# Kernel tuning notes

Measured on AMD Instinct MI355X. Metric: run time of the kernel, lower is better.

## Reference

```python
import math
import jax, jax.numpy as jnp
from jax import lax
import numpy as np

D_MODEL = 1024
BATCH = 2
SEQ = 8192
DEPTH = 2

GRID_W = 64
CTX_LEN = 256

DN_HEADS = 4
DN_DK = 128
DN_DV = 256
DN_QKW = DN_HEADS * DN_DK
DN_VW = DN_HEADS * DN_DV
DN_CONV_CH = 2 * DN_QKW + DN_VW
CONV_W = 5
RET_HEADS = 4
RET_DK = 128
RET_DV = 256
RET_QKW = RET_HEADS * RET_DK
RET_VW = RET_HEADS * RET_DV
ROPE_BASE = 10000.0
HG_HEADS = 8
HG_DK = 128
HG_DV = 128
HG_KW = HG_HEADS * HG_DK
HG_VW = HG_HEADS * HG_DV

N_BRANCH = 3
BRANCH_W = 1024
CHUNK = 64
HG_CHUNK = 32
NORM_EPS = 1e-6

SPLIT_SIZES = (DN_CONV_CH, DN_VW, 2 * DN_HEADS, 2 * DN_HEADS,
               RET_QKW, RET_QKW, RET_VW, RET_VW,
               HG_KW, 2 * HG_KW, HG_VW, HG_VW,
               N_BRANCH * D_MODEL)
IN_WIDTH = sum(SPLIT_SIZES)


def rms_norm(x, w):
    xf = x.astype(jnp.float32)
    y = xf * lax.rsqrt(jnp.mean(xf * xf, axis=-1, keepdims=True) + NORM_EPS)
    return (y * w.astype(jnp.float32)).astype(x.dtype)


def l2norm(x):
    return x * lax.rsqrt(jnp.sum(x * x, axis=-1, keepdims=True) + NORM_EPS)


def short_conv(x, w):
    pad = CONV_W // 2
    return lax.conv_general_dilated(x, w[:, None, :].astype(x.dtype), window_strides=(1,),
                                    padding=[(pad, pad)], dimension_numbers=('NWC', 'WIO', 'NWC'),
                                    feature_group_count=x.shape[-1])


def axial_rotary(x, row, col):
    half = x.shape[-1] // 2
    inv = ROPE_BASE ** (-jnp.arange(0, half, 2, dtype=jnp.float32) / half)
    ang = jnp.concatenate([row[:, None] * inv, col[:, None] * inv], axis=-1)[:, None, :]
    cos, sin = jnp.cos(ang), jnp.sin(ang)
    x1, x2 = x[..., 0::2], x[..., 1::2]
    return jnp.stack([x1 * cos - x2 * sin, x1 * sin + x2 * cos], axis=-1).reshape(x.shape)


def _heads(t, n_heads):
    B, T, _ = t.shape
    return t.reshape(B, T, n_heads, -1).transpose(0, 2, 1, 3)


def _chunks(t, c):
    B, H, T = t.shape[:3]
    return jnp.moveaxis(t.reshape(B, H, T // c, c, *t.shape[3:]), 2, 0)


def _unchunk(o):
    n, B, H, c, d = o.shape
    return jnp.moveaxis(o, 0, 2).reshape(B, H, n * c, d)


def gated_delta_scan(q, k, v, g, beta, s0):
    dk = q.shape[-1]
    qc, kc, vc, gc, bc = [_chunks(t, CHUNK) for t in (q, k, v, g, beta)]
    gcum = jnp.cumsum(gc, axis=-1)
    idx = jnp.arange(CHUNK)
    tril = idx[:, None] >= idx[None, :]
    strict = idx[:, None] > idx[None, :]
    dec = jnp.exp(jnp.where(tril, gcum[..., :, None] - gcum[..., None, :], -jnp.inf))
    kb = kc * bc[..., None]
    lower = jnp.where(strict, jnp.einsum('nbhid,nbhjd->nbhij', kb, kc) * dec, 0.0)
    a_mat = lower + jnp.eye(CHUNK, dtype=lower.dtype)
    rhs = jnp.concatenate([kb * jnp.exp(gcum)[..., None], vc * bc[..., None]], axis=-1)
    sol = lax.linalg.triangular_solve(a_mat, rhs, left_side=True, lower=True)
    w, u = sol[..., :dk], sol[..., dk:]
    attn = jnp.einsum('nbhid,nbhjd->nbhij', qc, kc) * dec
    qd = qc * jnp.exp(gcum)[..., None]
    kd = kc * jnp.exp(gcum[..., -1:] - gcum)[..., None]
    gl = jnp.exp(gcum[..., -1])

    def step(S, inp):
        wi, ui, ai, qi, ki, gi = inp
        vn = ui - jnp.einsum('bhid,bhdv->bhiv', wi, S)
        o = jnp.einsum('bhid,bhdv->bhiv', qi, S) + jnp.einsum('bhij,bhjv->bhiv', ai, vn)
        S = S * gi[..., None, None] + jnp.einsum('bhjd,bhjv->bhdv', ki, vn)
        return S, o

    S, o = lax.scan(step, s0, (w, u, attn, qd, kd, gl))
    return _unchunk(o), S


def retention_scan(q, k, v, g, s0):
    qc, kc, vc, gc = [_chunks(t, CHUNK) for t in (q, k, v, g)]
    gcum = jnp.cumsum(gc, axis=-1)
    idx = jnp.arange(CHUNK)
    tril = idx[:, None] >= idx[None, :]

    def step(S, inp):
        qi, ki, vi, gi = inp
        dec = jnp.exp(jnp.where(tril, gi[..., :, None] - gi[..., None, :], -jnp.inf))
        attn = jnp.einsum('bhid,bhjd->bhij', qi, ki) * dec
        o = (jnp.einsum('bhij,bhjv->bhiv', attn, vi)
             + jnp.einsum('bhid,bhdv->bhiv', qi * jnp.exp(gi)[..., None], S))
        S = (S * jnp.exp(gi[..., -1])[..., None, None]
             + jnp.einsum('bhjd,bhjv->bhdv', ki * jnp.exp(gi[..., -1:] - gi)[..., None], vi))
        return S, o

    S, o = lax.scan(step, s0, (qc, kc, vc, gcum))
    return _unchunk(o), S


def hgrn2_scan(q, k, v, g, s0):
    qc, kc, vc, gc = [_chunks(t, HG_CHUNK) for t in (q, k, v, g)]
    gcum = jnp.cumsum(gc, axis=-2)
    idx = jnp.arange(HG_CHUNK)
    tril = (idx[:, None] >= idx[None, :])[:, :, None]

    def step(S, inp):
        qi, ki, vi, gi = inp
        rel = jnp.exp(jnp.where(tril, gi[..., :, None, :] - gi[..., None, :, :], -jnp.inf))
        attn = jnp.einsum('bhid,bhjd,bhijd->bhij', qi, ki, rel)
        o = (jnp.einsum('bhij,bhjv->bhiv', attn, vi)
             + jnp.einsum('bhid,bhdv->bhiv', qi * jnp.exp(gi), S))
        S = (S * jnp.exp(gi[..., -1, :])[..., :, None]
             + jnp.einsum('bhjd,bhjv->bhdv', ki * jnp.exp(gi[..., -1:, :] - gi), vi))
        return S, o

    S, o = lax.scan(step, s0, (qc, kc, vc, gcum))
    return _unchunk(o), S


def bidirectional(scan_fn, ctx_args, lat_args, s0):
    flip = lambda t: jnp.flip(t, axis=2)
    (cf, cb), (lf, lb) = ctx_args, lat_args
    o_cf, s_f = scan_fn(*cf, s0)
    o_cb, s_b = scan_fn(*map(flip, cb), s0)
    o_lf, _ = scan_fn(*lf, s_f)
    o_lb, _ = scan_fn(*map(flip, lb), s_b)
    return o_cf + flip(o_cb), o_lf + flip(o_lb)


def mixer_inputs(h, w_in, conv_w, dn_a_log, dn_dt_bias, ret_log_gamma, hg_lower, rot):
    f32 = jnp.float32
    B, T, _ = h.shape
    p = jnp.einsum('btd,de->bte', h, w_in)
    bounds = np.cumsum(SPLIT_SIZES)[:-1].tolist()
    (dn_qkv, dn_gate, dn_a, dn_b, r_q, r_k, r_v, r_gate,
     hg_q, hg_f, hg_i, hg_gate, merge) = jnp.split(p, bounds, axis=-1)

    qkv = jax.nn.silu(short_conv(dn_qkv, conv_w)).astype(f32)
    q, k, v = jnp.split(qkv, [DN_QKW, 2 * DN_QKW], axis=-1)
    q = l2norm(_heads(q, DN_HEADS)) * DN_DK ** -0.5
    k = l2norm(_heads(k, DN_HEADS))
    v = _heads(v, DN_HEADS)
    a = dn_a.astype(f32).reshape(B, T, 2, DN_HEADS).transpose(2, 0, 3, 1)
    b = dn_b.astype(f32).reshape(B, T, 2, DN_HEADS).transpose(2, 0, 3, 1)
    g = (-jnp.exp(dn_a_log.astype(f32))[:, None, :, None]
         * jax.nn.softplus(a + dn_dt_bias.astype(f32)[:, None, :, None]))
    beta = jax.nn.sigmoid(b)
    dn = tuple((q, k, v, g[d], beta[d]) for d in range(2))

    rq = r_q.astype(f32).reshape(B, T, RET_HEADS, RET_DK)
    rk = r_k.astype(f32).reshape(B, T, RET_HEADS, RET_DK)
    if rot is not None:
        rq, rk = axial_rotary(rq, *rot), axial_rotary(rk, *rot)
    rq = rq.transpose(0, 2, 1, 3)
    rk = rk.transpose(0, 2, 1, 3) * RET_DK ** -0.5
    rv = _heads(r_v, RET_HEADS).astype(f32)
    lam = jnp.broadcast_to(ret_log_gamma[:, None, :, None], (2, B, RET_HEADS, T))
    ret = tuple((rq, rk, rv, lam[d]) for d in range(2))

    hq = jax.nn.silu(_heads(hg_q, HG_HEADS).astype(f32))
    hi = _heads(hg_i, HG_HEADS).astype(f32)
    f = jax.nn.sigmoid(hg_f.astype(f32).reshape(B, T, 2, HG_KW))
    f = hg_lower + (1.0 - hg_lower) * f
    f = f.reshape(B, T, 2, HG_HEADS, HG_DK).transpose(2, 0, 3, 1, 4)
    hg = tuple((hq, 1.0 - f[d], hi, jnp.log(f[d])) for d in range(2))

    return dn, ret, hg, (dn_gate, r_gate, hg_gate), merge


def branch_out(o, gate, norm_w):
    B, H, T, dv = o.shape
    o = rms_norm(o.transpose(0, 2, 1, 3), norm_w).reshape(B, T, H * dv)
    return o.astype(gate.dtype) * jax.nn.silu(gate)


def merge_branches(branches, merge, w_branch, w_out):
    B, T, _ = merge.shape
    gates = jax.nn.sigmoid(merge.reshape(B, T, N_BRANCH, D_MODEL))
    y = jnp.einsum('btw,wd->btd', branches[0], w_branch[0]) * gates[:, :, 0]
    for i in range(1, N_BRANCH):
        y = y + jnp.einsum('btw,wd->btd', branches[i], w_branch[i]) * gates[:, :, i]
    return jnp.einsum('btd,de->bte', y, w_out)


def setup_inputs(seed: int = 0) -> dict:
    key = jax.random.key(seed)
    ks = jax.random.split(key, 20)
    f32 = jnp.float32
    nrm = lambda k, shape, s: jax.random.normal(k, shape, f32) * s
    x = nrm(ks[0], (BATCH, SEQ, D_MODEL), 1.0)
    c = nrm(ks[1], (BATCH, D_MODEL), 1.0)
    ctx = nrm(ks[2], (BATCH, CTX_LEN, D_MODEL), 1.0)
    c_ctx = nrm(ks[3], (D_MODEL,), 1.0)
    norm_w = 1.0 + nrm(ks[4], (DEPTH, D_MODEL), 0.02)
    ada_w = nrm(ks[5], (DEPTH, D_MODEL, 3 * D_MODEL), 0.5 * D_MODEL ** -0.5)
    ada_b = nrm(ks[6], (DEPTH, 3 * D_MODEL), 0.02)
    w_in = nrm(ks[7], (DEPTH, D_MODEL, IN_WIDTH), D_MODEL ** -0.5)
    dn_conv = nrm(ks[8], (DEPTH, CONV_W, DN_CONV_CH), CONV_W ** -0.5)
    dn_a_log = jnp.log(jax.random.uniform(ks[9], (DEPTH, 2, DN_HEADS), f32, 1.0, 16.0))
    dt = jnp.exp(jax.random.uniform(ks[10], (DEPTH, 2, DN_HEADS), f32, math.log(1e-3), math.log(1e-1)))
    dn_dt_bias = dt + jnp.log(-jnp.expm1(-dt))
    dn_norm_w = 1.0 + nrm(ks[11], (DEPTH, DN_DV), 0.02)
    gamma_logit = jnp.log(2.0 ** (5.0 + jnp.arange(RET_HEADS, dtype=f32)) - 1.0)
    ret_decay = gamma_logit + nrm(ks[12], (DEPTH, 2, RET_HEADS), 0.01)
    ret_norm_w = 1.0 + nrm(ks[13], (DEPTH, RET_DV), 0.02)
    hg_lb = nrm(ks[14], (DEPTH, 2, HG_KW), 0.1)
    hg_norm_w = 1.0 + nrm(ks[15], (DEPTH, HG_DV), 0.02)
    w_branch = nrm(ks[16], (DEPTH, N_BRANCH, BRANCH_W, D_MODEL), BRANCH_W ** -0.5)
    w_out = nrm(ks[17], (DEPTH, D_MODEL, D_MODEL), D_MODEL ** -0.5)
    final_norm_w = 1.0 + nrm(ks[18], (D_MODEL,), 0.02)
    return {"x": x, "c": c, "ctx": ctx, "c_ctx": c_ctx, "norm_w": norm_w, "ada_w": ada_w,
            "ada_b": ada_b, "w_in": w_in, "dn_conv": dn_conv, "dn_a_log": dn_a_log,
            "dn_dt_bias": dn_dt_bias, "dn_norm_w": dn_norm_w, "ret_decay": ret_decay,
            "ret_norm_w": ret_norm_w, "hg_lb": hg_lb, "hg_norm_w": hg_norm_w,
            "w_branch": w_branch, "w_out": w_out, "final_norm_w": final_norm_w}


def reference(x, c, ctx, c_ctx, norm_w, ada_w, ada_b, w_in, dn_conv, dn_a_log, dn_dt_bias, dn_norm_w,
              ret_decay, ret_norm_w, hg_lb, hg_norm_w, w_branch, w_out, final_norm_w):
    f32 = jnp.float32
    B, n_tok, _ = x.shape
    rows = n_tok // GRID_W
    row = jnp.repeat(jnp.arange(rows, dtype=f32), GRID_W)
    col = jnp.tile(jnp.arange(GRID_W, dtype=f32), rows)
# ... rest of the reference not shown
```

## Files before the change

kernel.hip:

```cpp
#include <hip/hip_runtime.h>
#include <hip/hip_cooperative_groups.h>
#include <cstdio>
namespace cg = cooperative_groups;

#ifndef ONE_LAUNCH
#define ONE_LAUNCH 1
#endif
#ifndef ONLY_Q
#define ONLY_Q -1
#endif
#define QSEL(n) (ONLY_Q < 0 || ONLY_Q == (n))

typedef unsigned short u16;
using bf16x8 = __attribute__((ext_vector_type(8))) short;
using bf16x4 = __attribute__((ext_vector_type(4))) short;
using f32x4 = __attribute__((ext_vector_type(4))) float;
#define DI __device__ __forceinline__

constexpr int T_LAT = 16384, T_ALL = 16896, NCH = 264;
constexpr int WROWS = 18448;
constexpr int W_BR = 14352, W_OUT = 17424;
constexpr size_t al(size_t x) { return (x + 255) & ~(size_t)255; }
constexpr size_t SZ_WT = (size_t)WROWS * 1024 * 2;
constexpr size_t SZ_TOK1K = (size_t)T_ALL * 1024 * 2;
constexpr size_t OFF_WT = 0;
constexpr size_t OFF_H = OFF_WT + al(SZ_WT);
constexpr size_t OFF_MOD = OFF_H + al(SZ_TOK1K);
constexpr size_t OFF_ROT = OFF_MOD + al(2 * 3 * 3072 * 4);
constexpr size_t OFF_GB = OFF_ROT + al(128 * 32 * 2 * 4);
constexpr size_t OFF_CTX1 = OFF_GB + al((size_t)T_ALL * 16 * 4);
constexpr size_t OFF_HALO = OFF_CTX1 + al(512 * 1024 * 4);
constexpr size_t OFF_DNSC = OFF_HALO + al((size_t)NCH * 4 * 2048 * 2);
constexpr size_t OFF_HGDEC = OFF_DNSC + al((size_t)NCH * 4 * 2 * 192 * 4);
constexpr size_t OFF_BAR = OFF_HGDEC + al((size_t)NCH * 8 * 2 * 128 * 4);
constexpr size_t OFF_A = OFF_BAR + 4096;
constexpr size_t OFF_B = OFF_A + 4 * SZ_TOK1K;
constexpr size_t OFF_C = OFF_B + SZ_TOK1K;
constexpr size_t OFF_D = OFF_C + SZ_TOK1K;
constexpr size_t OFF_E = OFF_D + 2 * SZ_TOK1K;
constexpr size_t WS_TOTAL = OFF_E + 3 * SZ_TOK1K;
static_assert(WS_TOTAL <= 470286336ull, "workspace too large");

constexpr int SMEM_BYTES = 72960;

struct Params {
  const float *x, *c, *ctx, *c_ctx, *norm_w, *ada_w, *ada_b, *w_in, *dn_conv, *dn_a_log, *dn_dt_bias, *dn_norm_w,
      *ret_decay, *ret_norm_w, *hg_lb, *hg_norm_w, *w_branch, *w_out, *final_norm_w;
  float* out;
  char* ws;
  int ph_lo, ph_hi;
};

DI int laneid_v() { int t; asm volatile("v_mbcnt_lo_u32_b32 %0, -1, 0\n\tv_mbcnt_hi_u32_b32 %0, -1, %0" : "=v"(t)); return t; }
#define tidx() (WV * 64 + laneid_v())
DI u16 f2bf(float f) { unsigned u = __float_as_uint(f); u += 0x7fffu + ((u >> 16) & 1u); return (u16)(u >> 16); }
DI float bf2f(u16 h) { return __uint_as_float(((unsigned)h) << 16); }
DI unsigned pack2(float a, float b) { return (unsigned)f2bf(a) | ((unsigned)f2bf(b) << 16); }
DI float sigm(float x) { return 1.f / (1.f + __expf(-x)); }
DI float silu(float x) { return x / (1.f + __expf(-x)); }
DI float wsum(float v) {
#pragma unroll
  for (int o = 32; o > 0; o >>= 1) v += __shfl_xor(v, o, 64);
  return v;
}
DI f32x4 mfma16(bf16x8 a, bf16x8 b, f32x4 c) { return __builtin_amdgcn_mfma_f32_16x16x32_bf16(a, b, c, 0, 0, 0); }
DI bf16x8 pack8(f32x4 lo, f32x4 hi) {
  bf16x8 r;
  r[0] = (short)f2bf(lo[0]); r[1] = (short)f2bf(lo[1]); r[2] = (short)f2bf(lo[2]); r[3] = (short)f2bf(lo[3]);
  r[4] = (short)f2bf(hi[0]); r[5] = (short)f2bf(hi[1]); r[6] = (short)f2bf(hi[2]); r[7] = (short)f2bf(hi[3]);
  return r;
}
DI bf16x8 ld_perm(const char* rowp, int c0) {
  bf16x4 lo = *(const bf16x4*)(rowp + c0 * 2);
  bf16x4 hi = *(const bf16x4*)(rowp + c0 * 2 + 32);
  bf16x8 r;
  r[0] = lo[0]; r[1] = lo[1]; r[2] = lo[2]; r[3] = lo[3]; r[4] = hi[0]; r[5] = hi[1]; r[6] = hi[2]; r[7] = hi[3];
  return r;
}

DI int swz(int row, int ch) { return row * 128 + ((ch ^ (row & 7)) << 4); }

DI void gemm_kloop(const u16* __restrict__ A, const u16* __restrict__ W, f32x4 (&acc)[4][4], char* smem, const int WV) {
  const int tid = tidx(), lane = tid & 63, wid = tid >> 6, wn = wid >> 1, wt = wid & 1;
  const int fr = lane & 15, fq = lane >> 4;
  uint4 ra[4], rw[4];
  const int lrow = tid >> 3, lch = tid & 7;
  const u16* Ap = A + (size_t)lrow * 1024 + lch * 8;
  const u16* Wp = W + (size_t)lrow * 1024 + lch * 8;
#pragma unroll
  for (int i = 0; i < 4; i++) {
    ra[i] = *(const uint4*)(Ap + (size_t)i * 32 * 1024);
    rw[i] = *(const uint4*)(Wp + (size_t)i * 32 * 1024);
  }
#pragma unroll
  for (int i = 0; i < 4; i++) {
    *(uint4*)(smem + swz(lrow + i * 32, lch)) = rw[i];
    *(uint4*)(smem + 16384 + swz(lrow + i * 32, lch)) = ra[i];
  }
  __syncthreads();
  for (int kt = 0; kt < 16; kt++) {
    if (kt < 15) {
#pragma unroll
      for (int i = 0; i < 4; i++) {
        ra[i] = *(const uint4*)(Ap + (size_t)i * 32 * 1024 + (kt + 1) * 64);
        rw[i] = *(const uint4*)(Wp + (size_t)i * 32 * 1024 + (kt + 1) * 64);
      }
    }
    const char* sW = smem + (kt & 1) * 32768;
    const char* sA = sW + 16384;
#pragma unroll
    for (int ks = 0; ks < 2; ks++) {
      bf16x8 fw[4], fa[4];
#pragma unroll
      for (int i = 0; i < 4; i++) {
        fw[i] = *(const bf16x8*)(sW + swz(wn * 64 + i * 16 + fr, ks * 4 + fq));
        fa[i] = *(const bf16x8*)(sA + swz(wt * 64 + i * 16 + fr, ks * 4 + fq));
      }
#pragma unroll
      for (int ni = 0; ni < 4; ni++)
#pragma unroll
        for (int ti = 0; ti < 4; ti++) acc[ni][ti] = mfma16(fw[ni], fa[ti], acc[ni][ti]);
    }
    if (kt < 15) {
      char* dW = smem + ((kt + 1) & 1) * 32768;
#pragma unroll
      for (int i = 0; i < 4; i++) {
        *(uint4*)(dW + swz(lrow + i * 32, lch)) = rw[i];
        *(uint4*)(dW + 16384 + swz(lrow + i * 32, lch)) = ra[i];
      }
    }
    __syncthreads();
  }
}

enum { EPI_HG = 0, EPI_DNRET = 1, EPI_GATE = 2, EPI_OUT = 3 };

template <int EPI>
DI void gemm_tile(const Params& p, int l, int rt, int nti, char* smem) {
  const int WV = p.ph_hi;
  const int tid = tidx(), lane = tid & 63, wid = tid >> 6, wn = wid >> 1, wt = wid & 1;
  const int fr = lane & 15, fq = lane >> 4;
  const int row0 = rt * 128;
  const u16* WT = (const u16*)(p.ws + OFF_WT);
  const u16* A;
  int wrow, n0, mixer = 0;
  if (EPI == EPI_HG) { A = (const u16*)(p.ws + OFF_H); n0 = nti * 128; wrow = 6160 + n0; }
  else if (EPI == EPI_DNRET) { A = (const u16*)(p.ws + OFF_H); mixer = nti >> 4; n0 = (nti & 15) * 128; wrow = (mixer ? 3088 : 0) + n0; }
  else if (EPI == EPI_GATE) { A = (const u16*)(p.ws + OFF_H); mixer = nti >> 3; n0 = (nti & 7) * 128; wrow = (mixer == 0 ? 2048 : (mixer == 1 ? 5136 : 10256)) + n0; }
  else { A = (const u16*)(p.ws + OFF_B); n0 = nti * 128; wrow = W_OUT + n0; }
  f32x4 acc[4][4];
#pragma unroll
  for (int i = 0; i < 4; i++)
#pragma unroll
    for (int j = 0; j < 4; j++) acc[i][j] = f32x4{0.f, 0.f, 0.f, 0.f};
  gemm_kloop(A + (size_t)row0 * 1024, WT + (size_t)wrow * 1024, acc, smem, WV);

  const float* ROT = (const float*)(p.ws + OFF_ROT);
  const float* MOD = (const float*)(p.ws + OFF_MOD);
#pragma unroll
  for (int ti = 0; ti < 4; ti++) {
    const int token = row0 + wt * 64 + ti * 16 + fr;
#pragma unroll
    for (int ni = 0; ni < 4; ni++) {
      const int nl = n0 + wn * 64 + ni * 16 + fq * 4;
      f32x4 v = acc[ni][ti];
      if (EPI == EPI_HG) {
        if (nl < 1024) { v[0] = silu(v[0]); v[1] = silu(v[1]); v[2] = silu(v[2]); v[3] = silu(v[3]); }
        u16* dst = (u16*)(p.ws + OFF_A) + (size_t)token * 4096 + nl;
        *(uint2*)dst = uint2{pack2(v[0], v[1]), pack2(v[2], v[3])};
      } else if (EPI == EPI_DNRET) {
        if (mixer == 0) {
          uint2 pk = uint2{pack2(v[0], v[1]), pack2(v[2], v[3])};
          u16* dst = (u16*)(p.ws + OFF_A) + (size_t)token * 2048 + nl;
          *(uint2*)dst = pk;
          const int tm = token & 63;
          if (tm < 2 || tm >= 62) {
            const int slot = tm < 2 ? tm : tm - 60;
            u16* hd = (u16*)(p.ws + OFF_HALO) + ((size_t)(token >> 6) * 4 + slot) * 2048 + nl;
            *(uint2*)hd = pk;
          }
        } else {
          if (nl < 1024) {
            if (token < T_LAT) {
              const int t = token & 8191, ri = t >> 6, ci = t & 63;
              const int d = nl & 127;
#pragma unroll
              for (int pp = 0; pp < 2; pp++) {
                const int pidx = (d >> 1) + pp;
                const float* rp = pidx < 32 ? ROT + (ri * 32 + pidx) * 2 : ROT + (ci * 32 + (pidx - 32)) * 2;
                const float cs = rp[0], sn = rp[1];
                const float x1 = v[2 * pp], x2 = v[2 * pp + 1];
                v[2 * pp] = x1 * cs - x2 * sn;
                v[2 * pp + 1] = x1 * sn + x2 * cs;
              }
            }
            if (nl >= 512) { const float s = 0.08838834764831845f; v[0] *= s; v[1] *= s; v[2] *= s; v[3] *= s; }
          }
          u16* dst = (u16*)(p.ws + OFF_A + 2 * SZ_TOK1K) + (size_t)token * 2048 + nl;
          *(uint2*)dst = uint2{pack2(v[0], v[1]), pack2(v[2], v[3])};
        }
      } else if (EPI == EPI_GATE) {
        char* base = mixer == 0 ? p.ws + OFF_E : (mixer == 1 ? p.ws + OFF_E + SZ_TOK1K : p.ws + OFF_D);
        u16* dst = (u16*)base + (size_t)token * 1024 + nl;
        uint2 on = *(const uint2*)dst;
        float o0 = bf2f((u16)(on.x & 0xffff)), o1 = bf2f((u16)(on.x >> 16)), o2 = bf2f((u16)(on.y & 0xffff)), o3 = bf2f((u16)(on.y >> 16));
        *(uint2*)dst = uint2{pack2(o0 * silu(v[0]), o1 * silu(v[1])), pack2(o2 * silu(v[2]), o3 * silu(v[3]))};
      } else {
        const int vec = token < T_LAT ? (token >> 13) : 2;
        const f32x4 gt = *(const f32x4*)(MOD + ((size_t)l * 3 + vec) * 3072 + 2048 + nl);
        const float* src;
        float* dst;
        if (token < T_LAT) {
          src = (l == 0 ? p.x : (const float*)p.out) + (size_t)token * 1024 + nl;
          dst = p.out + (size_t)token * 1024 + nl;
        } else {
          src = p.ctx + (size_t)(token - T_LAT) * 1024 + nl;
          dst = (float*)(p.ws + OFF_CTX1) + (size_t)(token - T_LAT) * 1024 + nl;
        }
        f32x4 xi = *(const f32x4*)src;
        f32x4 r;
        r[0] = xi[0] + gt[0] * v[0]; r[1] = xi[1] + gt[1] * v[1]; r[2] = xi[2] + gt[2] * v[2]; r[3] = xi[3] + gt[3] * v[3];
        *(f32x4*)dst = r;
// ... 381 lines not shown
  }
  __syncthreads();
  f32x4 acc[4];
  xyT(sQ, sK, w, acc, WV);
  const int fr = lane & 15, fq = lane >> 4;
  u16* AUX = (u16*)(p.ws + OFF_C) + (size_t)(c * 4 + h) * 2 * 4096;
#pragma unroll
  for (int dir = 0; dir < 2; dir++) {
    const float rd = p.ret_decay[l * 8 + dir * 4 + h];
    const float lam = fminf(rd, 0.f) - log1pf(__expf(-fabsf(rd)));
#pragma unroll
    for (int jt = 0; jt < 4; jt++)
#pragma unroll
      for (int j = 0; j < 4; j++) {
        const int i = w * 16 + fq * 4 + j, jj = jt * 16 + fr;
        const int dd = dir == 0 ? i - jj : jj - i;
        const float v = dd >= 0 ? acc[jt][j] * __expf(lam * (float)dd) : 0.f;
        AUX[(size_t)dir * 4096 + i * 64 + jj] = f2bf(v);
      }
  }
  __syncthreads();
}

DI void hg_prep_unit(const Params& p, int l, int c, int h, char* smem) {
  const int WV = p.ph_hi;
  const int tid = tidx();
  u16* QFI = (u16*)(p.ws + OFF_A);
  u16* HGX = (u16*)(p.ws + OFF_B);
  float* sG = (float*)smem;
  u16* sQ = (u16*)(smem + 32768);
  u16* sK = (u16*)(smem + 49152);
  float* sTot = (float*)(smem + 65536);
  const int row0 = c * 64;
#pragma unroll
  for (int i = 0; i < 4; i++) {
    const int id = tid + i * 256, r = id >> 4, ch = id & 15;
    const uint4 v = *(const uint4*)(QFI + (size_t)(row0 + r) * 4096 + h * 128 + ch * 8);
    const unsigned vv[4] = {v.x, v.y, v.z, v.w};
#pragma unroll
    for (int e = 0; e < 4; e++) {
      sQ[(ch * 8 + e * 2) * 64 + r] = (u16)(vv[e] & 0xffff);
      sQ[(ch * 8 + e * 2 + 1) * 64 + r] = (u16)(vv[e] >> 16);
    }
  }
  __syncthreads();
  const int half = tid >> 7, d = tid & 127;
#pragma unroll 1
  for (int dir = 1; dir >= 0; dir--) {
    float lo = 0.f;
    if (l == 1) {
      const float b0 = p.hg_lb[dir * 1024 + h * 128 + d], b1 = p.hg_lb[2048 + dir * 1024 + h * 128 + d];
      lo = sigm(b1 - b0);
    }
    float run = 0.f;
    {
      const u16* xs = QFI + (size_t)row0 * 4096 + 1024 + dir * 1024 + h * 128 + d;
      float xv[32];
#pragma unroll
      for (int i = 0; i < 32; i++) xv[i] = bf2f(xs[(size_t)(half * 32 + (dir == 0 ? i : 31 - i)) * 4096]);
#pragma unroll
      for (int i = 0; i < 32; i++) {
        const int ii = dir == 0 ? i : 31 - i;
        const int t = half * 32 + ii;
        const float x = xv[i];
        const float sg = sigm(x);
        const float f = lo + (1.f - lo) * sg;
        const float omf = (1.f - lo) * (1.f - sg);
        run += __log2f(f);
        sG[d * 64 + t] = run;
        sK[d * 64 + t] = f2bf(omf);
      }
      sTot[half * 128 + d] = run;
    }
    __syncthreads();
    {
      const float t0 = sTot[d], t1 = sTot[128 + d];
      const float gtot = t0 + t1;
      const float add = dir == 0 ? (half == 1 ? t0 : 0.f) : (half == 0 ? t1 : 0.f);
      u16* qdst = dir == 0 ? QFI + (size_t)row0 * 4096 + h * 128 + d : HGX + (size_t)row0 * 1024 + h * 128 + d;
      const size_t qp = dir == 0 ? 4096 : 1024;
      u16* kdst = QFI + (size_t)row0 * 4096 + 1024 + dir * 1024 + h * 128 + d;
#pragma unroll 8
      for (int i = 0; i < 32; i++) {
        const int t = half * 32 + i;
        const float G = sG[d * 64 + t] + add;
        sG[d * 64 + t] = G;
        qdst[(size_t)t * qp] = f2bf(bf2f(sQ[d * 64 + t]) * exp2f(G));
        kdst[(size_t)t * 4096] = f2bf(bf2f(sK[d * 64 + t]) * exp2f(gtot - G));
      }
      if (half == 0) ((float*)(p.ws + OFF_HGDEC))[((size_t)(c * 8 + h) * 2 + dir) * 128 + d] = exp2f(gtot);
    }
    __syncthreads();
    {
      const int lane = tid & 63, I = tid >> 6, fr = lane & 15, fq = lane >> 4;
      const int rt = dir == 0 ? I * 16 - 1 : I * 16 + 16;
      const bool hasref = dir == 0 ? (I > 0) : (I < 3);
      bf16x8 af[4];
#pragma unroll
      for (int ks = 0; ks < 4; ks++) {
        asm volatile("" ::: "memory");
#pragma unroll
        for (int j = 0; j < 8; j++) {
          const int dd = ks * 32 + fq * 8 + j;
          const float R = hasref ? sG[dd * 64 + rt] : 0.f;
          const float e = exp2f(fmaxf(sG[dd * 64 + I * 16 + fr] - R, -120.f));
          af[ks][j] = (short)f2bf(bf2f(sQ[dd * 64 + I * 16 + fr]) * e);
        }
      }
      u16* AUX = (u16*)(p.ws + OFF_C) + ((size_t)(c * 8 + h) * 2 + dir) * 4096;
#pragma unroll 1
      for (int J = 0; J < 4; J++) {
        const bool actv = dir == 0 ? (J <= I) : (J >= I);
        f32x4 acc = f32x4{0.f, 0.f, 0.f, 0.f};
        if (actv) {
#pragma unroll
          for (int ks = 0; ks < 4; ks++) {
            asm volatile("" ::: "memory");
            bf16x8 bfr;
#pragma unroll
            for (int j = 0; j < 8; j++) {
              const int dd = ks * 32 + fq * 8 + j;
              const float R = hasref ? sG[dd * 64 + rt] : 0.f;
              const float e = exp2f(fminf(R - sG[dd * 64 + J * 16 + fr], 120.f));
              bfr[j] = (short)f2bf(bf2f(sK[dd * 64 + J * 16 + fr]) * e);
            }
            acc = mfma16(af[ks], bfr, acc);
          }
        }
#pragma unroll
        for (int jj = 0; jj < 4; jj++) {
          const int i = I * 16 + fq * 4 + jj, j = J * 16 + fr;
          const bool valid = actv && (dir == 0 ? (j <= i) : (j >= i));
          AUX[i * 64 + j] = f2bf(valid ? acc[jj] : 0.f);
        }
      }
    }
    __syncthreads();
  }
}

struct ScanDesc {
  const u16 *q, *k, *v;
  int qp, kp, vp;
  const u16* aux;
  size_t aux_cs;
  int attn_off, ainv_off;
  u16* o;
  int mixer, b, dir;
  const float* sc;
  size_t sc_cs;
  float lam;
};

template <int MIXER>
DI void scan_unit(const ScanDesc& s, char* smem, const int WV) {
  const int tid = tidx(), lane = tid & 63, w = tid >> 6;
  const int fr = lane & 15, fq = lane >> 4;
  char* sQm = smem;
  char* sKm = smem + 17408;
  char* sKT = smem + 34816;
  char* sAT = smem + 53248;
  char* sAI = smem + 62464;
  float* sSC = (float*)(smem + 71680);
  f32x4 S[8];
#pragma unroll
  for (int i = 0; i < 8; i++) S[i] = f32x4{0.f, 0.f, 0.f, 0.f};
  for (int step = 0; step < 132; step++) {
    int c;
    if (s.dir == 0) c = step < 4 ? 256 + 4 * s.b + step : 128 * s.b + (step - 4);
    else c = step < 4 ? 256 + 4 * s.b + (3 - step) : 128 * s.b + (131 - step);
    const int row0 = c * 64;
    const u16* qbase = s.q + (size_t)row0 * s.qp;
    const u16* kbase = s.k + (size_t)row0 * s.kp;
    const u16* vbase = s.v + (size_t)row0 * s.vp;
#pragma unroll
    for (int i = 0; i < 4; i++) {
      const int id = tid + i * 256, r = id >> 4, ch = id & 15;
      *(uint4*)(sQm + r * 272 + ch * 16) = *(const uint4*)(qbase + (unsigned)(r * s.qp + ch * 8));
      const uint4 kv = *(const uint4*)(kbase + (unsigned)(r * s.kp + ch * 8));
      *(uint4*)(sKm + r * 272 + ch * 16) = kv;
      const unsigned vv[4] = {kv.x, kv.y, kv.z, kv.w};
#pragma unroll
      for (int e = 0; e < 4; e++) {
        *(u16*)(sKT + (ch * 8 + e * 2) * 144 + r * 2) = (u16)(vv[e] & 0xffff);
        *(u16*)(sKT + (ch * 8 + e * 2 + 1) * 144 + r * 2) = (u16)(vv[e] >> 16);
      }
    }
#pragma unroll
    for (int i = 0; i < 2; i++) {
      const int id = tid + i * 256, r = id >> 3, ch = id & 7;
      const u16* ab = s.aux + (size_t)c * s.aux_cs;
      *(uint4*)(sAT + r * 144 + ch * 16) = *(const uint4*)(ab + s.attn_off + (unsigned)(r * 64 + ch * 8));
      if (MIXER == 0) *(uint4*)(sAI + r * 144 + ch * 16) = *(const uint4*)(ab + s.ainv_off + (unsigned)(r * 64 + ch * 8));
    }
    float egl = 1.f;
    if (MIXER == 0) {
      const float* sc = s.sc + (size_t)c * s.sc_cs;
      if (tid < 128) sSC[tid] = sc[tid];
      egl = sc[128];
    } else if (MIXER == 1) {
      if (tid < 64) {
        const float e1 = s.dir == 0 ? (float)(tid + 1) : (float)(64 - tid);
        sSC[tid] = __expf(s.lam * e1);
        sSC[64 + tid] = __expf(s.lam * (64.f - e1));
      }
      egl = __expf(s.lam * 64.f);
    } else {
      if (tid < 128) sSC[tid] = s.sc[(size_t)c * s.sc_cs + tid];
    }
    f32x4 V[4];
#pragma unroll
    for (int mt = 0; mt < 4; mt++)
#pragma unroll
      for (int j = 0; j < 4; j++) V[mt][j] = bf2f(vbase[(unsigned)((mt * 16 + fq * 4 + j) * s.vp + w * 16 + fr)]);
    __syncthreads();
    bf16x8 Sb[4];
#pragma unroll
    for (int ks = 0; ks < 4; ks++) Sb[ks] = pack8(S[2 * ks], S[2 * ks + 1]);
    f32x4 vn[4];
    if (MIXER == 0) {
      f32x4 P[4];
#pragma unroll
      for (int mt = 0; mt < 4; mt++) {
        P[mt] = f32x4{0.f, 0.f, 0.f, 0.f};
#pragma unroll
        for (int ks = 0; ks < 4; ks++) P[mt] = mfma16(ld_perm(sKm + (mt * 16 + fr) * 272, ks * 32 + fq * 4), Sb[ks], P[mt]);
      }
#pragma unroll
      for (int mt = 0; mt < 4; mt++)
#pragma unroll
        for (int j = 0; j < 4; j++) P[mt][j] = V[mt][j] - sSC[mt * 16 + fq * 4 + j] * P[mt][j];
      bf16x8 rb[2];
#pragma unroll
      for (int ks = 0; ks < 2; ks++) rb[ks] = pack8(P[2 * ks], P[2 * ks + 1]);
#pragma unroll
      for (int mt = 0; mt < 4; mt++) {
        vn[mt] = f32x4{0.f, 0.f, 0.f, 0.f};
#pragma unroll
        for (int ks = 0; ks < 2; ks++) vn[mt] = mfma16(ld_perm(sAI + (mt * 16 + fr) * 144, ks * 32 + fq * 4), rb[ks], vn[mt]);
      }
    } else {
#pragma unroll
      for (int mt = 0; mt < 4; mt++) vn[mt] = V[mt];
    }
    bf16x8 vb[2];
#pragma unroll
    for (int ks = 0; ks < 2; ks++) vb[ks] = pack8(vn[2 * ks], vn[2 * ks + 1]);
    u16* obase = s.o + (size_t)row0 * 1024;
#pragma unroll
    for (int mt = 0; mt < 4; mt++) {
      f32x4 o0 = f32x4{0.f, 0.f, 0.f, 0.f};
#pragma unroll
      for (int ks = 0; ks < 4; ks++) o0 = mfma16(ld_perm(sQm + (mt * 16 + fr) * 272, ks * 32 + fq * 4), Sb[ks], o0);
      if (MIXER != 2) {
#pragma unroll
        for (int j = 0; j < 4; j++) o0[j] *= sSC[mt * 16 + fq * 4 + j];
      }
#pragma unroll
      for (int ks = 0; ks < 2; ks++) o0 = mfma16(ld_perm(sAT + (mt * 16 + fr) * 144, ks * 32 + fq * 4), vb[ks], o0);
#pragma unroll
      for (int j = 0; j < 4; j++) obase[(unsigned)((mt * 16 + fq * 4 + j) * 1024 + w * 16 + fr)] = f2bf(o0[j]);
    }
    if (MIXER != 2) {
#pragma unroll
      for (int mt = 0; mt < 4; mt++)
#pragma unroll
        for (int j = 0; j < 4; j++) vn[mt][j] *= sSC[64 + mt * 16 + fq * 4 + j];
#pragma unroll
      for (int ks = 0; ks < 2; ks++) vb[ks] = pack8(vn[2 * ks], vn[2 * ks + 1]);
    }
#pragma unroll
    for (int mt = 0; mt < 8; mt++) {
      if (MIXER == 2) {
#pragma unroll
        for (int j = 0; j < 4; j++) S[mt][j] *= sSC[mt * 16 + fq * 4 + j];
      } else {
#pragma unroll
        for (int j = 0; j < 4; j++) S[mt][j] *= egl;
      }
#pragma unroll
      for (int ks = 0; ks < 2; ks++) S[mt] = mfma16(ld_perm(sKT + (mt * 16 + fr) * 144, ks * 32 + fq * 4), vb[ks], S[mt]);
    }
    __syncthreads();
  }
}

DI void scan_phase_hg(const Params& p, char* smem) {
  const int WV = p.ph_hi;
  for (int u = blockIdx.x; u < 64; u += gridDim.x) {
    const int dir = u & 1, vg = (u >> 1) & 1, h = (u >> 2) & 7, b = u >> 5;
    ScanDesc s;
    s.q = dir == 0 ? (const u16*)(p.ws + OFF_A) + h * 128 : (const u16*)(p.ws + OFF_B) + h * 128;
    s.qp = dir == 0 ? 4096 : 1024;
    s.k = (const u16*)(p.ws + OFF_A) + 1024 + dir * 1024 + h * 128; s.kp = 4096;
    s.v = (const u16*)(p.ws + OFF_A) + 3072 + h * 128 + vg * 64; s.vp = 4096;
    s.aux = (const u16*)(p.ws + OFF_C) + (size_t)(h * 2 + dir) * 4096; s.aux_cs = 8 * 2 * 4096; s.attn_off = 0; s.ainv_off = 0;
    s.o = (u16*)(p.ws + OFF_D + (dir ? SZ_TOK1K : 0)) + h * 128 + vg * 64;
    s.mixer = 2; s.b = b; s.dir = dir;
    s.sc = (const float*)(p.ws + OFF_HGDEC) + (size_t)(h * 2 + dir) * 128; s.sc_cs = 8 * 2 * 128; s.lam = 0.f;
    scan_unit<2>(s, smem, WV);
  }
}
DI void scan_phase_dnret(const Params& p, int l, char* smem) {
  const int WV = p.ph_hi;
  for (int u = blockIdx.x; u < 128; u += gridDim.x) {
    const int mixer = u & 1, dir = (u >> 1) & 1, vg = (u >> 2) & 3, h = (u >> 4) & 3, b = u >> 6;
    ScanDesc s;
    const u16* base = (const u16*)(p.ws + OFF_A + (mixer ? 2 * SZ_TOK1K : 0));
    s.q = base + h * 128; s.k = base + 512 + h * 128; s.v = base + 1024 + h * 256 + vg * 64;
    s.qp = s.kp = s.vp = 2048;
    s.mixer = mixer; s.b = b; s.dir = dir;
    if (mixer == 0) {
      s.aux = (const u16*)(p.ws + OFF_B) + (size_t)(h * 2 + dir) * 2 * 4096; s.aux_cs = 4 * 4 * 4096; s.ainv_off = 0; s.attn_off = 4096;
      s.sc = (const float*)(p.ws + OFF_DNSC) + (size_t)(h * 2 + dir) * 192; s.sc_cs = 4 * 2 * 192; s.lam = 0.f;
      s.o = (u16*)(dir == 0 ? p.ws + OFF_E : p.ws + OFF_D + SZ_TOK1K) + h * 256 + vg * 64;
      scan_unit<0>(s, smem, WV);
    } else {
      s.aux = (const u16*)(p.ws + OFF_C) + (size_t)(h * 2 + dir) * 4096; s.aux_cs = 4 * 2 * 4096; s.attn_off = 0; s.ainv_off = 0;
      const float rd = p.ret_decay[l * 8 + dir * 4 + h];
      s.lam = fminf(rd, 0.f) - log1pf(__expf(-fabsf(rd)));
      s.sc = nullptr; s.sc_cs = 0;
      s.o = (u16*)(p.ws + OFF_E + (dir == 0 ? SZ_TOK1K : 2 * SZ_TOK1K)) + h * 256 + vg * 64;
      scan_unit<1>(s, smem, WV);
    }
  }
}

DI void onorm_rows(u16* of, const u16* ob, const float* nw, int dv, int unit, int nunits_stride, const int WV) {
  const int lane = tidx() & 63, w = tidx() >> 6;
  for (int row = unit * 4 + w; row < T_ALL; row += nunits_stride * 4) {
    u16* pf = of + (size_t)row * 1024 + lane * 16;
    const u16* pb = ob + (size_t)row * 1024 + lane * 16;
    float v[16];
#pragma unroll
    for (int hv = 0; hv < 2; hv++) {
      const uint4 a = *(const uint4*)(pf + hv * 8), b = *(const uint4*)(pb + hv * 8);
      const unsigned aa[4] = {a.x, a.y, a.z, a.w}, bb[4] = {b.x, b.y, b.z, b.w};
#pragma unroll
      for (int e = 0; e < 4; e++) {
        v[hv * 8 + e * 2] = bf2f((u16)(aa[e] & 0xffff)) + bf2f((u16)(bb[e] & 0xffff));
        v[hv * 8 + e * 2 + 1] = bf2f((u16)(aa[e] >> 16)) + bf2f((u16)(bb[e] >> 16));
      }
    }
    float ss = 0.f;
#pragma unroll
    for (int e = 0; e < 16; e++) ss += v[e] * v[e];
    const int nl = dv / 16;
    for (int o = 1; o < nl; o <<= 1) ss += __shfl_xor(ss, o, 64);
    const float rstd = rsqrtf(ss / (float)dv + 1e-6f);
    const int dcol = (lane * 16) % dv;
    unsigned o8[8];
#pragma unroll
    for (int e = 0; e < 8; e++) o8[e] = pack2(v[2 * e] * rstd * nw[dcol + 2 * e], v[2 * e + 1] * rstd * nw[dcol + 2 * e + 1]);
    *(uint4*)pf = uint4{o8[0], o8[1], o8[2], o8[3]};
    *(uint4*)(pf + 8) = uint4{o8[4], o8[5], o8[6], o8[7]};
  }
}

DI void final_norm(const Params& p) {
  const int WV = p.ph_hi;
  const int lane = tidx() & 63, w = tidx() >> 6;
  for (int row = blockIdx.x * 4 + w; row < T_LAT; row += gridDim.x * 4) {
    float* xr = p.out + (size_t)row * 1024;
    f32x4 xv[4];
    float ss = 0.f;
#pragma unroll
    for (int i = 0; i < 4; i++) {
      xv[i] = *(const f32x4*)(xr + i * 256 + lane * 4);
      ss += xv[i][0] * xv[i][0] + xv[i][1] * xv[i][1] + xv[i][2] * xv[i][2] + xv[i][3] * xv[i][3];
    }
    ss = wsum(ss);
    const float rstd = rsqrtf(ss * (1.f / 1024.f) + 1e-6f);
#pragma unroll
    for (int i = 0; i < 4; i++) {
      const f32x4 wv = *(const f32x4*)(p.final_norm_w + i * 256 + lane * 4);
      f32x4 r;
#pragma unroll
      for (int j = 0; j < 4; j++) r[j] = xv[i][j] * rstd * wv[j];
      *(f32x4*)(xr + i * 256 + lane * 4) = r;
    }
  }
}

DI void run_phase(const Params& p, int ph, char* smem) {
  const int WV = p.ph_hi;
  const int G = gridDim.x, B = blockIdx.x;
  if (ph == 0) { if (QSEL(11)) phase_pro(p, smem); return; }
  if (ph == 23) { if (QSEL(12)) final_norm(p); return; }
  const int l = (ph - 1) / 11, q = (ph - 1) % 11;
  const bool last = l == 1;
  switch (q) {
    case 0: if (!QSEL(0)) break;
      if (l == 1) for (int u = B; u < WCONV_UNITS; u += G) wconv_unit(p, 1, u, smem);
      phase_norm(p, l, smem);
      break;
    case 1: if (!QSEL(1)) break;
      for (int t = B; t < 132 * 32; t += G) gemm_tile<EPI_HG>(p, l, t % 132, t / 132, smem);
      break;
    case 2: if (!QSEL(2)) break;
      for (int u = B; u < NCH * 8; u += G) hg_prep_unit(p, l, u >> 3, u & 7, smem);
      break;
    case 3: if (!QSEL(3)) break; scan_phase_hg(p, smem); break;
    case 4: if (!QSEL(4)) break;
      for (int t = B; t < 132 * 32; t += G) gemm_tile<EPI_DNRET>(p, l, t % 132, t / 132, smem);
      onorm_rows((u16*)(p.ws + OFF_D), (const u16*)(p.ws + OFF_D + SZ_TOK1K), p.hg_norm_w + l * 128, 128, B, G, WV);
      break;
    case 5: if (!QSEL(5)) break;
      for (int u = B; u < NCH * 8; u += G) {
        if (u < NCH * 4) dn_prep_unit(p, l, u >> 2, u & 3, smem);
        else ret_prep_unit(p, l, (u - NCH * 4) >> 2, u & 3, smem);
      }
      break;
    case 6: if (!QSEL(6)) break; scan_phase_dnret(p, l, smem); break;
    case 7: if (!QSEL(7)) break;
      onorm_rows((u16*)(p.ws + OFF_E), (const u16*)(p.ws + OFF_D + SZ_TOK1K), p.dn_norm_w + l * 256, 256, B, G, WV);
      onorm_rows((u16*)(p.ws + OFF_E + SZ_TOK1K), (const u16*)(p.ws + OFF_E + 2 * SZ_TOK1K), p.ret_norm_w + l * 256, 256, B, G, WV);
      break;
    case 8: if (!QSEL(8)) break; {
      const int nrt = last ? 128 : 132;
      for (int t = B; t < nrt * 24; t += G) gemm_tile<EPI_GATE>(p, l, t % nrt, t / nrt, smem);
    } break;
    case 9: if (!QSEL(9)) break; {
      const int nrt = last ? 128 : 132;
      for (int t = B; t < nrt * 8; t += G) merge_tile(p, t % nrt, t / nrt, smem);
    } break;
    case 10: if (!QSEL(10)) break; {
      const int nrt = last ? 128 : 132;
      for (int t = B; t < nrt * 8; t += G) gemm_tile<EPI_OUT>(p, l, t % nrt, t / nrt, smem);
    } break;
  }
}

DI void grid_barrier(unsigned* ctr, unsigned target) {
  asm volatile("s_waitcnt vmcnt(0) lgkmcnt(0)" ::: "memory");
  __syncthreads();
  if (__builtin_amdgcn_workitem_id_x() == 0) {
    __builtin_amdgcn_fence(__ATOMIC_RELEASE, "agent");
    asm volatile("s_waitcnt vmcnt(0)" ::: "memory");
    __hip_atomic_fetch_add(ctr, 1u, __ATOMIC_RELAXED, __HIP_MEMORY_SCOPE_AGENT);
    while (__hip_atomic_load(ctr, __ATOMIC_RELAXED, __HIP_MEMORY_SCOPE_AGENT) < target) __builtin_amdgcn_s_sleep(1);
    __builtin_amdgcn_fence(__ATOMIC_ACQUIRE, "agent");
    asm volatile("s_waitcnt vmcnt(0)" ::: "memory");
  }
  __syncthreads();
}

__global__ void __launch_bounds__(256, 2) mk(Params p) {
  extern __shared__ __attribute__((aligned(16))) char smem[];
  p.ph_hi = __builtin_amdgcn_readfirstlane((int)__builtin_amdgcn_workitem_id_x() >> 6);
#if ONE_LAUNCH
  cg::grid_group grid = cg::this_grid();
  unsigned* bar = (unsigned*)(p.ws + OFF_BAR);
  const unsigned G = gridDim.x;
  run_phase(p, 0, smem);
  grid.sync();
#define PH(n) run_phase(p, n, smem); grid_barrier(bar, (unsigned)(n) * G);
  PH(1) PH(2) PH(3) PH(4) PH(5) PH(6) PH(7) PH(8) PH(9) PH(10) PH(11)
  PH(12) PH(13) PH(14) PH(15) PH(16) PH(17) PH(18) PH(19) PH(20) PH(21) PH(22)
  run_phase(p, 23, smem);
#else
  run_phase(p, p.ph_lo, smem);
#endif
}

extern "C" void kernel_launch(void* const* d_in, const int* in_sizes, int n_in, void* d_out,
                              int out_size, void* d_ws, size_t ws_size, hipStream_t stream) {
  static int grid_blocks = 0;
  if (!grid_blocks) {
    int dev = 0, cus = 0, per_cu = 0;
    (void)hipGetDevice(&dev);
    (void)hipDeviceGetAttribute(&cus, hipDeviceAttributeMultiprocessorCount, dev);
    (void)hipFuncSetAttribute((const void*)mk, hipFuncAttributeMaxDynamicSharedMemorySize, SMEM_BYTES);
    (void)hipOccupancyMaxActiveBlocksPerMultiprocessor(&per_cu, mk, 256, SMEM_BYTES);
    if (per_cu > 2) per_cu = 2;
    if (per_cu < 1) per_cu = 1;
    grid_blocks = cus * per_cu;
  }
  Params p{};
  const float** f = (const float**)&p;
  for (int i = 0; i < 19; i++) f[i] = (const float*)d_in[i];
  p.out = (float*)d_out;
  p.ws = (char*)d_ws;
#if ONE_LAUNCH
  p.ph_lo = 0; p.ph_hi = 24;
  (void)hipMemsetAsync((char*)d_ws + OFF_BAR, 0, 256, stream);
  void* args[] = {&p};
  (void)hipLaunchCooperativeKernel((void*)mk, dim3(grid_blocks), dim3(256), args, SMEM_BYTES, stream);
#else
  for (int ph = 0; ph < 24; ph++) {
    p.ph_lo = ph; p.ph_hi = ph + 1;
    void* args[] = {&p};
    (void)hipLaunchCooperativeKernel((void*)mk, dim3(grid_blocks), dim3(256), args, SMEM_BYTES, stream);
  }
#endif
}
```

Before: 7.132 ms.

## Prefetch next scan chunk into registers and use LDS transpose reads for K^T

```diff
diff --git a/kernel.hip b/kernel.hip
--- a/kernel.hip
+++ b/kernel.hip
@@ -15,6 +15,7 @@
 using bf16x8 = __attribute__((ext_vector_type(8))) short;
 using bf16x4 = __attribute__((ext_vector_type(4))) short;
 using f32x4 = __attribute__((ext_vector_type(4))) float;
+using u32x4 = __attribute__((ext_vector_type(4))) unsigned;
 #define DI __device__ __forceinline__
 
 constexpr int T_LAT = 16384, T_ALL = 16896, NCH = 264;
@@ -68,6 +69,14 @@
   bf16x8 r;
   r[0] = (short)f2bf(lo[0]); r[1] = (short)f2bf(lo[1]); r[2] = (short)f2bf(lo[2]); r[3] = (short)f2bf(lo[3]);
   r[4] = (short)f2bf(hi[0]); r[5] = (short)f2bf(hi[1]); r[6] = (short)f2bf(hi[2]); r[7] = (short)f2bf(hi[3]);
+  return r;
+}
+typedef __attribute__((address_space(3))) bf16x4* lds_v4p;
+DI bf16x8 ld_tr2(unsigned a_lo, unsigned a_hi) {
+  const bf16x4 lo = __builtin_amdgcn_ds_read_tr16_b64_v4i16((lds_v4p)(size_t)a_lo);
+  const bf16x4 hi = __builtin_amdgcn_ds_read_tr16_b64_v4i16((lds_v4p)(size_t)a_hi);
+  bf16x8 r;
+  r[0] = lo[0]; r[1] = lo[1]; r[2] = lo[2]; r[3] = lo[3]; r[4] = hi[0]; r[5] = hi[1]; r[6] = hi[2]; r[7] = hi[3];
   return r;
 }
 DI bf16x8 ld_perm(const char* rowp, int c0) {
@@ -755,52 +764,89 @@
   float lam;
 };
 
+DI int scan_chunk_of(int dir, int b, int step) {
+  if (dir == 0) return step < 4 ? 256 + 4 * b + step : 128 * b + (step - 4);
+  return step < 4 ? 256 + 4 * b + (3 - step) : 128 * b + (131 - step);
+}
+template <int MIXER>
+DI void scan_prefetch(const u16* sq, const u16* sk, const u16* sv, int qp, int kp, int vp, const u16* saux, size_t aux_cs, int attn_off, int ainv_off,
+                      const float* ssc, size_t sc_cs, int c, int tid, int w, int fr, int fq, u32x4 (&rq)[4], u32x4 (&rk)[4], u32x4 (&rat)[2], u32x4 (&rai)[2],
+                      unsigned (&rv)[8], float& rsc, float& regl) {
+  struct { const u16 *q, *k, *v; int qp, kp, vp; const u16* aux; size_t aux_cs; int attn_off, ainv_off; const float* sc; size_t sc_cs; } s =
+      {sq, sk, sv, qp, kp, vp, saux, aux_cs, attn_off, ainv_off, ssc, sc_cs};
+  const int row0 = c * 64;
+  const u16* qbase = s.q + (size_t)row0 * s.qp;
+  const u16* kbase = s.k + (size_t)row0 * s.kp;
+  const u16* vbase = s.v + (size_t)row0 * s.vp;
+  const unsigned qoff = (unsigned)((tid >> 4) * s.qp + (tid & 15) * 8);
+  const unsigned koff = (unsigned)((tid >> 4) * s.kp + (tid & 15) * 8);
+#pragma unroll
+  for (int i = 0; i < 4; i++) {
+    rq[i] = *(const u32x4*)(qbase + (size_t)(i * 16) * s.qp + qoff);
+    rk[i] = *(const u32x4*)(kbase + (size_t)(i * 16) * s.kp + koff);
+  }
+  const u16* ab = s.aux + (size_t)c * s.aux_cs;
+  const unsigned aoff = (unsigned)((tid >> 3) * 64 + (tid & 7) * 8);
+#pragma unroll
+  for (int i = 0; i < 2; i++) {
+    rat[i] = *(const u32x4*)(ab + s.attn_off + i * 32 * 64 + aoff);
+    if (MIXER == 0) rai[i] = *(const u32x4*)(ab + s.ainv_off + i * 32 * 64 + aoff);
+  }
+  if (MIXER == 0) {
+    const float* sc = s.sc + (size_t)c * s.sc_cs;
+    if (tid < 128) rsc = sc[tid];
+    regl = sc[128];
+  } else if (MIXER == 2) {
+    if (tid < 128) rsc = s.sc[(size_t)c * s.sc_cs + tid];
+  }
+  const unsigned voff = (unsigned)(fq * 4 * s.vp + w * 16 + fr);
+#pragma unroll
+  for (int mt = 0; mt < 4; mt++)
+#pragma unroll
+    for (int jp = 0; jp < 2; jp++) {
+      const unsigned lo = (vbase + (size_t)(mt * 16 + jp * 2) * s.vp)[voff];
+      const unsigned hi = (vbase + (size_t)(mt * 16 + jp * 2 + 1) * s.vp)[voff];
+      rv[mt * 2 + jp] = lo | (hi << 16);
+    }
+}
+
 template <int MIXER>
 DI void scan_unit(const ScanDesc& s, char* smem, const int WV) {
   const int tid = tidx(), lane = tid & 63, w = tid >> 6;
   const int fr = lane & 15, fq = lane >> 4;
   char* sQm = smem;
   char* sKm = smem + 17408;
-  char* sKT = smem + 34816;
+  const unsigned km_tr = (unsigned)(size_t)sKm + (unsigned)((fq * 4 + ((lane & 15) >> 2)) * 272 + (lane & 3) * 8);
   char* sAT = smem + 53248;
   char* sAI = smem + 62464;
   float* sSC = (float*)(smem + 71680);
   f32x4 S[8];
 #pragma unroll
   for (int i = 0; i < 8; i++) S[i] = f32x4{0.f, 0.f, 0.f, 0.f};
+  u32x4 rq[4], rk[4], rat[2], rai[2];
+  rai[0] = u32x4{0u, 0u, 0u, 0u}; rai[1] = rai[0];
+  unsigned rv[8];
+  float rsc = 0.f, regl = 1.f;
+  scan_prefetch<MIXER>(s.q, s.k, s.v, s.qp, s.kp, s.vp, s.aux, s.aux_cs, s.attn_off, s.ainv_off, s.sc, s.sc_cs, scan_chunk_of(s.dir, s.b, 0), tid, w, fr, fq, rq, rk, rat, rai, rv, rsc, regl);
   for (int step = 0; step < 132; step++) {
-    int c;
-    if (s.dir == 0) c = step < 4 ? 256 + 4 * s.b + step : 128 * s.b + (step - 4);
-    else c = step < 4 ? 256 + 4 * s.b + (3 - step) : 128 * s.b + (131 - step);
+    const int c = scan_chunk_of(s.dir, s.b, step);
     const int row0 = c * 64;
-    const u16* qbase = s.q + (size_t)row0 * s.qp;
-    const u16* kbase = s.k + (size_t)row0 * s.kp;
-    const u16* vbase = s.v + (size_t)row0 * s.vp;
 #pragma unroll
     for (int i = 0; i < 4; i++) {
       const int id = tid + i * 256, r = id >> 4, ch = id & 15;
-      *(uint4*)(sQm + r * 272 + ch * 16) = *(const uint4*)(qbase + (unsigned)(r * s.qp + ch * 8));
-      const uint4 kv = *(const uint4*)(kbase + (unsigned)(r * s.kp + ch * 8));
-      *(uint4*)(sKm + r * 272 + ch * 16) = kv;
-      const unsigned vv[4] = {kv.x, kv.y, kv.z, kv.w};
-#pragma unroll
-      for (int e = 0; e < 4; e++) {
-        *(u16*)(sKT + (ch * 8 + e * 2) * 144 + r * 2) = (u16)(vv[e] & 0xffff);
-        *(u16*)(sKT + (ch * 8 + e * 2 + 1) * 144 + r * 2) = (u16)(vv[e] >> 16);
-      }
+      *(u32x4*)(sQm + r * 272 + ch * 16) = rq[i];
+      *(u32x4*)(sKm + r * 272 + ch * 16) = rk[i];
     }
 #pragma unroll
     for (int i = 0; i < 2; i++) {
       const int id = tid + i * 256, r = id >> 3, ch = id & 7;
-      const u16* ab = s.aux + (size_t)c * s.aux_cs;
-      *(uint4*)(sAT + r * 144 + ch * 16) = *(const uint4*)(ab + s.attn_off + (unsigned)(r * 64 + ch * 8));
-      if (MIXER == 0) *(uint4*)(sAI + r * 144 + ch * 16) = *(const uint4*)(ab + s.ainv_off + (unsigned)(r * 64 + ch * 8));
+      *(u32x4*)(sAT + r * 144 + ch * 16) = rat[i];
+      if (MIXER == 0) *(u32x4*)(sAI + r * 144 + ch * 16) = rai[i];
     }
     float egl = 1.f;
     if (MIXER == 0) {
-      const float* sc = s.sc + (size_t)c * s.sc_cs;
-      if (tid < 128) sSC[tid] = sc[tid];
-      egl = sc[128];
+      if (tid < 128) sSC[tid] = rsc;
+      egl = regl;
     } else if (MIXER == 1) {
       if (tid < 64) {
         const float e1 = s.dir == 0 ? (float)(tid + 1) : (float)(64 - tid);
@@ -809,14 +855,16 @@
       }
       egl = __expf(s.lam * 64.f);
     } else {
-      if (tid < 128) sSC[tid] = s.sc[(size_t)c * s.sc_cs + tid];
+      if (tid < 128) sSC[tid] = rsc;
     }
     f32x4 V[4];
 #pragma unroll
-    for (int mt = 0; mt < 4; mt++)
-#pragma unroll
-      for (int j = 0; j < 4; j++) V[mt][j] = bf2f(vbase[(unsigned)((mt * 16 + fq * 4 + j) * s.vp + w * 16 + fr)]);
+    for (int mt = 0; mt < 4; mt++) {
+      V[mt][0] = bf2f((u16)(rv[mt * 2] & 0xffff)); V[mt][1] = bf2f((u16)(rv[mt * 2] >> 16));
+      V[mt][2] = bf2f((u16)(rv[mt * 2 + 1] & 0xffff)); V[mt][3] = bf2f((u16)(rv[mt * 2 + 1] >> 16));
+    }
     __syncthreads();
+    if (step + 1 < 132) scan_prefetch<MIXER>(s.q, s.k, s.v, s.qp, s.kp, s.vp, s.aux, s.aux_cs, s.attn_off, s.ainv_off, s.sc, s.sc_cs, scan_chunk_of(s.dir, s.b, step + 1), tid, w, fr, fq, rq, rk, rat, rai, rv, rsc, regl);
     bf16x8 Sb[4];
 #pragma unroll
     for (int ks = 0; ks < 4; ks++) Sb[ks] = pack8(S[2 * ks], S[2 * ks + 1]);
@@ -882,7 +930,8 @@
         for (int j = 0; j < 4; j++) S[mt][j] *= egl;
       }
 #pragma unroll
-      for (int ks = 0; ks < 2; ks++) S[mt] = mfma16(ld_perm(sKT + (mt * 16 + fr) * 144, ks * 32 + fq * 4), vb[ks], S[mt]);
+      for (int ks = 0; ks < 2; ks++)
+        S[mt] = mfma16(ld_tr2(km_tr + (unsigned)((ks * 32) * 272 + mt * 32), km_tr + (unsigned)((ks * 32 + 16) * 272 + mt * 32)), vb[ks], S[mt]);
     }
     __syncthreads();
   }
@@ -1041,7 +1090,7 @@
     __builtin_amdgcn_fence(__ATOMIC_RELEASE, "agent");
     asm volatile("s_waitcnt vmcnt(0)" ::: "memory");
     __hip_atomic_fetch_add(ctr, 1u, __ATOMIC_RELAXED, __HIP_MEMORY_SCOPE_AGENT);
-    while (__hip_atomic_load(ctr, __ATOMIC_RELAXED, __HIP_MEMORY_SCOPE_AGENT) < target) __builtin_amdgcn_s_sleep(1);
+    while (__hip_atomic_load(ctr, __ATOMIC_RELAXED, __HIP_MEMORY_SCOPE_AGENT) < target) __builtin_amdgcn_s_sleep(16);
     __builtin_amdgcn_fence(__ATOMIC_ACQUIRE, "agent");
     asm volatile("s_waitcnt vmcnt(0)" ::: "memory");
   }
```

New measurement: 6.783 ms. -4.9%, faster.
